# Optimization experiments

Hardware: AMD Instinct MI355X
Metric: run time of the kernel (lower is better)

Reference implementation:

```python
"""Hybrid decoder trunk: DEPTH pre-RMSNorm residual layers, each a single mixer sub-layer with two parallel token mixers
(native sparse attention and forgetting attention) on the same normalised input, Griffin-style sigmoid-gated merge,
one output projection, plain residual add, final RMSNorm.

Inputs:  x (BATCH, SEQ, D_MODEL) float32 plus per-layer stacked parameters (leading axis DEPTH).
Output:  (BATCH, SEQ, D_MODEL).
"""
import jax, jax.numpy as jnp
from jax import lax
import numpy as np

D_MODEL = 1024
BATCH = 32
SEQ = 2048
DEPTH = 4

HEAD_DIM = 64
NSA_HEADS = 16
NSA_GROUPS = 2
NSA_HPG = NSA_HEADS // NSA_GROUPS
NSA_WIDTH = NSA_HEADS * HEAD_DIM
CMP_BLOCK = 32
CMP_STRIDE = 16
CMP_HIDDEN = 2 * HEAD_DIM
SEL_BLOCK = 64
SEL_TOPK = 8
WINDOW = 512
SEL_Q_BLOCK = 64
FOX_HEADS = 16
FOX_WIDTH = FOX_HEADS * HEAD_DIM
Q_BLOCK = 128
ROPE_THETA = 10000.0
RMS_EPS = 1e-6
NEG_INF = -1e30
FORCED_SCORE = 1e4

SPLITS = (
    NSA_WIDTH,
    3 * 2 * NSA_GROUPS * HEAD_DIM,
    3 * NSA_HEADS,
    NSA_WIDTH,
    FOX_WIDTH,
    FOX_WIDTH,
    FOX_WIDTH,
    FOX_HEADS,
    FOX_WIDTH,
    2 * D_MODEL,
)
IN_COLS = sum(SPLITS)


def rms_norm(x, g):
    xf = x.astype(jnp.float32)
    y = xf * lax.rsqrt(jnp.mean(xf * xf, axis=-1, keepdims=True) + RMS_EPS)
    return (y * g.astype(jnp.float32)).astype(x.dtype)


def rope_tables(T, dtype):
    inv = ROPE_THETA ** (-jnp.arange(0, HEAD_DIM, 2, dtype=jnp.float32) / HEAD_DIM)
    ang = jnp.arange(T, dtype=jnp.float32)[:, None] * inv[None, :]
    return jnp.cos(ang).astype(dtype), jnp.sin(ang).astype(dtype)


def rope(x, cos, sin):
    d2 = HEAD_DIM // 2
    shape = (1, x.shape[1]) + (1,) * (x.ndim - 3) + (d2,)
    c, s = cos.reshape(shape), sin.reshape(shape)
    x1, x2 = x[..., :d2], x[..., d2:]
    return jnp.concatenate([x1 * c - x2 * s, x2 * c + x1 * s], axis=-1)


def masked_softmax(s, mask):
    p = jax.nn.softmax(jnp.where(mask, s, NEG_INF), axis=-1)
    return jnp.where(mask, p, 0.0)


def compress(k, pe, w1, w2):
    T = k.shape[1]
    n_cmp = (T - CMP_BLOCK) // CMP_STRIDE + 1
    idx = np.arange(n_cmp)[:, None] * CMP_STRIDE + np.arange(CMP_BLOCK)[None, :]
    blk = k[:, idx] + pe[None, None, :, None, :]
    hid = jax.nn.silu(jnp.einsum('bnlgd,ldh->bngh', blk, w1.reshape(CMP_BLOCK, HEAD_DIM, CMP_HIDDEN)))
    return jnp.einsum('bngh,hd->bngd', hid, w2)


def nsa_mixer(q, kv, gate_logits, pe_k, w1_k, w2_k, pe_v, w1_v, w2_v, cos, sin):
    B, T = q.shape[0], q.shape[1]
    G, HPG, D = NSA_GROUPS, NSA_HPG, HEAD_DIM
    scale = D ** -0.5
    q = q.reshape(B, T, NSA_HEADS, D)
    kv = kv.reshape(B, T, 6, G, D)
    k_c, v_c, k_s, v_s, k_w, v_w = [kv[:, :, i] for i in range(6)]
    t = jnp.arange(T)

    k_cmp = compress(k_c, pe_k, w1_k, w2_k)
    v_cmp = compress(v_c, pe_v, w1_v, w2_v)
    n_cmp = k_cmp.shape[1]
    qg = q.reshape(B, T, G, HPG, D)
    s_cmp = jnp.einsum('btghd,bngd->bghtn', qg, k_cmp).astype(jnp.float32) * scale
    blk_end = jnp.arange(n_cmp) * CMP_STRIDE + CMP_BLOCK - 1
    cmp_mask = blk_end[None, :] <= t[:, None]
    p_cmp = masked_softmax(s_cmp, cmp_mask)
    o_cmp = jnp.einsum('bghtn,bngd->btghd', p_cmp.astype(v_cmp.dtype), v_cmp)

    n_sel = T // SEL_BLOCK
    ci = np.arange(n_cmp)[:, None] * CMP_STRIDE
    sj = np.arange(n_sel)[None, :] * SEL_BLOCK
    overlap = jnp.asarray(((ci < sj + SEL_BLOCK) & (ci + CMP_BLOCK > sj)).astype(np.float32))
    imp = jnp.einsum('bghtn,nj->bgtj', p_cmp, overlap)
    sel_ids = jnp.arange(n_sel)
    cur = t // SEL_BLOCK
    forced = (sel_ids[None, :] == 0) | (sel_ids[None, :] == cur[:, None]) | (sel_ids[None, :] == cur[:, None] - 1)
    valid = sel_ids[None, :] * SEL_BLOCK <= t[:, None]
    score = jnp.where(forced, FORCED_SCORE, jnp.where(valid, imp, -1.0))
    k_top = min(SEL_TOPK, n_sel)
    _, sel_idx = lax.top_k(score, k_top)

    qr = rope(q, cos, sin).reshape(B, T, G, HPG, D)
    kb = rope(k_s, cos, sin).reshape(B, n_sel, SEL_BLOCK, G, D).transpose(0, 3, 1, 2, 4)
    vb = v_s.reshape(B, n_sel, SEL_BLOCK, G, D).transpose(0, 3, 1, 2, 4)
    n_qs = T // SEL_Q_BLOCK
    q_chunks = jnp.moveaxis(qr.reshape(B, n_qs, SEL_Q_BLOCK, G, HPG, D), 1, 0)
    idx_chunks = jnp.moveaxis(sel_idx.reshape(B, G, n_qs, SEL_Q_BLOCK, k_top), 2, 0)
    t_chunks = t.reshape(n_qs, SEL_Q_BLOCK)
    bi = jnp.arange(B)[:, None, None, None]
    gi = jnp.arange(G)[None, :, None, None]

    def sel_step(args):
        qc, ic, tc = args
        kg = kb[bi, gi, ic]
        vg = vb[bi, gi, ic]
        s = jnp.einsum('bqghd,bgqnld->bghqnl', qc, kg).astype(jnp.float32) * scale
        tok = ic[..., None] * SEL_BLOCK + jnp.arange(SEL_BLOCK)
        mask = (tok <= tc[None, None, :, None, None])[:, :, None]
        p = masked_softmax(s.reshape(B, G, HPG, SEL_Q_BLOCK, k_top * SEL_BLOCK),
                           mask.reshape(B, G, 1, SEL_Q_BLOCK, k_top * SEL_BLOCK))
        p = p.reshape(B, G, HPG, SEL_Q_BLOCK, k_top, SEL_BLOCK)
        return jnp.einsum('bghqnl,bgqnld->bqghd', p.astype(vg.dtype), vg)

    o_slc = lax.map(sel_step, (q_chunks, idx_chunks, t_chunks))
    o_slc = jnp.moveaxis(o_slc, 0, 1).reshape(B, T, G, HPG, D)

    kwp = jnp.pad(rope(k_w, cos, sin), ((0, 0), (WINDOW, 0), (0, 0), (0, 0)))
    vwp = jnp.pad(v_w, ((0, 0), (WINDOW, 0), (0, 0), (0, 0)))
    n_qw = T // Q_BLOCK
    qw_chunks = jnp.moveaxis(qr.reshape(B, n_qw, Q_BLOCK, G, HPG, D), 1, 0)
    starts = jnp.arange(n_qw, dtype=jnp.int32) * Q_BLOCK

    def win_step(args):
        qc, s0 = args
        kc = lax.dynamic_slice_in_dim(kwp, s0, WINDOW + Q_BLOCK, axis=1)
        vc = lax.dynamic_slice_in_dim(vwp, s0, WINDOW + Q_BLOCK, axis=1)
        tq = s0 + jnp.arange(Q_BLOCK)
        sk = s0 - WINDOW + jnp.arange(WINDOW + Q_BLOCK)
        mask = (sk[None, :] <= tq[:, None]) & (sk[None, :] > tq[:, None] - WINDOW) & (sk[None, :] >= 0)
        s = jnp.einsum('bqghd,bkgd->bghqk', qc, kc).astype(jnp.float32) * scale
        p = masked_softmax(s, mask)
        return jnp.einsum('bghqk,bkgd->bqghd', p.astype(vc.dtype), vc)

    o_win = lax.map(win_step, (qw_chunks, starts))
    o_win = jnp.moveaxis(o_win, 0, 1).reshape(B, T, G, HPG, D)

    g = jax.nn.sigmoid(gate_logits).reshape(B, T, 3, G, HPG)[..., None]
    o = g[:, :, 0] * o_cmp + g[:, :, 1] * o_slc + g[:, :, 2] * o_win
    return o.reshape(B, T, NSA_WIDTH)


def fox_mixer(q, k, v, f_logits, b_f):
    B, T = q.shape[0], q.shape[1]
    H, D = FOX_HEADS, HEAD_DIM
    scale = D ** -0.5
    q = q.reshape(B, T, H, D)
    k = k.reshape(B, T, H, D)
    v = v.reshape(B, T, H, D)
    log_f = jax.nn.log_sigmoid(f_logits.astype(jnp.float32) + b_f.astype(jnp.float32))
    F = jnp.cumsum(log_f, axis=1).transpose(0, 2, 1)
    n_q = T // Q_BLOCK
    q_chunks = jnp.moveaxis(q.reshape(B, n_q, Q_BLOCK, H, D), 1, 0)
    F_chunks = jnp.moveaxis(F.reshape(B, H, n_q, Q_BLOCK), 2, 0)
    starts = jnp.arange(n_q, dtype=jnp.int32) * Q_BLOCK
    key_pos = jnp.arange(T)

    def fox_step(args):
        qc, Fq, s0 = args
        s = jnp.einsum('bqhd,bkhd->bhqk', qc, k).astype(jnp.float32) * scale
        s = s + Fq[..., None] - F[:, :, None, :]
        mask = key_pos[None, :] <= (s0 + jnp.arange(Q_BLOCK))[:, None]
        p = masked_softmax(s, mask)
        return jnp.einsum('bhqk,bkhd->bqhd', p.astype(v.dtype), v)

    o = lax.map(fox_step, (q_chunks, F_chunks, starts))
    return jnp.moveaxis(o, 0, 1).reshape(B, T, FOX_WIDTH)


def setup_inputs(seed: int = 0) -> dict:
    key = jax.random.key(seed)
    ks = jax.random.split(key, 14)
    f32 = jnp.float32

    def nrm(k, shape, scale):
        return jax.random.normal(k, shape, f32) * scale

    return {
        'x': nrm(ks[0], (BATCH, SEQ, D_MODEL), 1.0),
        'norm_g': 1.0 + nrm(ks[1], (DEPTH, D_MODEL), 0.01),
        'w_in': nrm(ks[2], (DEPTH, D_MODEL, IN_COLS), D_MODEL ** -0.5),
        'b_forget': jax.random.uniform(ks[3], (DEPTH, FOX_HEADS), f32, 1.0, 5.0),
        'cmp_pe_k': nrm(ks[4], (DEPTH, CMP_BLOCK, HEAD_DIM), 0.1),
        'cmp_w1_k': nrm(ks[5], (DEPTH, CMP_BLOCK * HEAD_DIM, CMP_HIDDEN), (CMP_BLOCK * HEAD_DIM) ** -0.5),
        'cmp_w2_k': nrm(ks[6], (DEPTH, CMP_HIDDEN, HEAD_DIM), CMP_HIDDEN ** -0.5),
        'cmp_pe_v': nrm(ks[7], (DEPTH, CMP_BLOCK, HEAD_DIM), 0.1),
        'cmp_w1_v': nrm(ks[8], (DEPTH, CMP_BLOCK * HEAD_DIM, CMP_HIDDEN), (CMP_BLOCK * HEAD_DIM) ** -0.5),
        'cmp_w2_v': nrm(ks[9], (DEPTH, CMP_HIDDEN, HEAD_DIM), CMP_HIDDEN ** -0.5),
        'w_proj_nsa': nrm(ks[10], (DEPTH, NSA_WIDTH, D_MODEL), NSA_WIDTH ** -0.5),
        'w_proj_fox': nrm(ks[11], (DEPTH, FOX_WIDTH, D_MODEL), FOX_WIDTH ** -0.5),
        'w_out': nrm(ks[12], (DEPTH, D_MODEL, D_MODEL), D_MODEL ** -0.5),
        'final_g': 1.0 + nrm(ks[13], (D_MODEL,), 0.01),
    }


def reference(x, norm_g, w_in, b_forget, cmp_pe_k, cmp_w1_k, cmp_w2_k, cmp_pe_v, cmp_w1_v, cmp_w2_v,
              w_proj_nsa, w_proj_fox, w_out, final_g):
    T = x.shape[1]
    cos, sin = rope_tables(T, x.dtype)
    split_at = np.cumsum(SPLITS)[:-1].tolist()
    for l in range(DEPTH):
        h = rms_norm(x, norm_g[l])
        proj = jnp.einsum('btd,dc->btc', h, w_in[l])
        q_a, kv_a, g_a, z_a, q_b, k_b, v_b, f_b, z_b, merge = jnp.split(proj, split_at, axis=-1)
        y_a = nsa_mixer(q_a, kv_a, g_a, cmp_pe_k[l], cmp_w1_k[l], cmp_w2_k[l],
                        cmp_pe_v[l], cmp_w1_v[l], cmp_w2_v[l], cos, sin) * jax.nn.silu(z_a)
        y_b = fox_mixer(q_b, k_b, v_b, f_b, b_forget[l]) * jax.nn.silu(z_b)
        r_a, r_b = jnp.split(merge, 2, axis=-1)
        merged = (jax.nn.sigmoid(r_a) * jnp.einsum('btc,cd->btd', y_a, w_proj_nsa[l])
                  + jax.nn.sigmoid(r_b) * jnp.einsum('btc,cd->btd', y_b, w_proj_fox[l]))
        x = x + jnp.einsum('btd,de->bte', merged, w_out[l])
    return rms_norm(x, final_g)
```

## Files before the change

kernel.hip:

```cpp
#include <hip/hip_runtime.h>
#include <hip/hip_cooperative_groups.h>
#include <cstdio>
namespace cg = cooperative_groups;

typedef __attribute__((ext_vector_type(8))) __bf16 bf16x8;
typedef __attribute__((ext_vector_type(16))) float f32x16;
typedef __attribute__((ext_vector_type(4))) float f32x4;
typedef __attribute__((ext_vector_type(2))) float f32x2;
typedef unsigned short u16;

#define TSEQ 2048
#define DM 1024
#define INC 9024
#define INCP 9216
#define C_QA 0
#define C_KV 1024
#define C_GA 1792
#define C_ZA 1840
#define C_QB 2864
#define C_KB 3888
#define C_VB 4912
#define C_QR 4912
#define C_FB 5936
#define C_ZB 5952
// ... 471 lines not shown
    __syncthreads();
  }
}

__device__ void gemm2_phase(const Params& P, int layer, char* smem) {
  const int CT = P.NB * TSEQ;
  const int nM = CT >> 8, nN = 4;
  const u16* p_ya = P.ya; const u16* p_yb = P.yb; const u16* p_wa = P.WpaT; const u16* p_wb = P.WpbT;
  for (int i = 0;; i++) {
    GTile u;
    if (!g_next(i, gridDim.x, blockIdx.x, nM, nN, u)) break;
    const int tid = opaque_tid(), wid = tid >> 6, lane = tid & 63, wr = wid >> 2, wc = wid & 3, fr = lane & 15, fq = lane >> 4;
    f32x4 acc[8][4];
    g_zero(acc);
#pragma unroll 1
    for (int pass = 0; pass < 2; pass++) {
      const u16* Ap = (pass ? p_yb : p_ya) + (size_t)(u.pm * 256) * DM;
      const u16* Bp = (pass ? p_wb : p_wa) + (size_t)layer * DM * DM + (size_t)(u.pn * 256) * DM;
      g_kloop(Ap, Bp, DM, smem, acc, tid);
      __builtin_amdgcn_sched_barrier(0);
      if (pass == 0) {
        const int tid1 = opaque_tid(), wid1 = tid1 >> 6, lane1 = tid1 & 63, wr1 = wid1 >> 2, wc1 = wid1 & 3, fr1 = lane1 & 15, fq1 = lane1 >> 4;
        const u16* pp = P.proj + (size_t)(u.pm * 256 + wr1 * 128 + fr1) * INC + u.pn * 256 + wc1 * 64 + fq1 * 4;
#pragma unroll
        for (int m = 0; m < 8; m++) {
#pragma unroll
          for (int n = 0; n < 4; n++) {
            const uint2 ra = *(const uint2*)(pp + (size_t)(m * 16) * INC + C_RA + n * 16);
            const uint2 rb = *(const uint2*)(pp + (size_t)(m * 16) * INC + C_RB + n * 16);
            acc[m][n][0] *= (1.f + __expf(-bflo(rb.x))) / (1.f + __expf(-bflo(ra.x)));
            acc[m][n][1] *= (1.f + __expf(-bfhi(rb.x))) / (1.f + __expf(-bfhi(ra.x)));
            acc[m][n][2] *= (1.f + __expf(-bflo(rb.y))) / (1.f + __expf(-bflo(ra.y)));
            acc[m][n][3] *= (1.f + __expf(-bfhi(rb.y))) / (1.f + __expf(-bfhi(ra.y)));
          }
          __builtin_amdgcn_sched_barrier(0);
        }
      }
    }
    {
      const int tid2 = opaque_tid(), wid2 = tid2 >> 6, lane2 = tid2 & 63, wr2 = wid2 >> 2, wc2 = wid2 & 3, fr2 = lane2 & 15, fq2 = lane2 >> 4;
      const u16* pp = P.proj + (size_t)(u.pm * 256 + wr2 * 128 + fr2) * INC + u.pn * 256 + wc2 * 64 + fq2 * 4;
#pragma unroll
      for (int m = 0; m < 8; m++) {
#pragma unroll
        for (int n = 0; n < 4; n++) {
          const uint2 rb = *(const uint2*)(pp + (size_t)(m * 16) * INC + C_RB + n * 16);
          acc[m][n][0] *= sigmoidf_(bflo(rb.x)); acc[m][n][1] *= sigmoidf_(bfhi(rb.x));
          acc[m][n][2] *= sigmoidf_(bflo(rb.y)); acc[m][n][3] *= sigmoidf_(bfhi(rb.y));
        }
        __builtin_amdgcn_sched_barrier(0);
      }
      wave_store_rows(smem + wid2 * 16384, P.h + (size_t)(u.pm * 256 + wr2 * 128) * DM + u.pn * 256 + wc2 * 64, DM, acc, lane2);
    }
    __syncthreads();
  }
}

__device__ void gemm3_phase(const Params& P, int layer, int chunk, char* smem) {
  const int CT = P.NB * TSEQ;
  const int nM = CT >> 8, nN = 4;
  const float* xs = (layer == 0 ? P.x_in : P.out) + (size_t)chunk * CT * DM;
  float* xd = P.out + (size_t)chunk * CT * DM;
  for (int i = 0;; i++) {
    GTile u;
    if (!g_next(i, gridDim.x, blockIdx.x, nM, nN, u)) break;
    const int tid = opaque_tid(), wid = tid >> 6, lane = tid & 63, wr = wid >> 2, wc = wid & 3, fr = lane & 15, fq = lane >> 4;
    f32x4 acc[8][4];
    g_zero(acc);
    g_kloop(P.h + (size_t)(u.pm * 256) * DM, P.WoT + (size_t)layer * DM * DM + (size_t)(u.pn * 256) * DM, DM, smem, acc, tid);
    const size_t off = (size_t)(u.pm * 256 + wr * 128 + fr) * DM + u.pn * 256 + wc * 64 + fq * 4;
#pragma unroll
    for (int m = 0; m < 8; m++) {
#pragma unroll
      for (int n = 0; n < 4; n++) {
        const float4 xo = *(const float4*)(xs + off + (size_t)(m * 16) * DM + n * 16);
        *(float4*)(xd + off + (size_t)(m * 16) * DM + n * 16) =
            make_float4(xo.x + acc[m][n][0], xo.y + acc[m][n][1], xo.z + acc[m][n][2], xo.w + acc[m][n][3]);
      }
      __builtin_amdgcn_sched_barrier(0);
    }
  }
}

__device__ void pb_phase(const Params& P, int layer, char* smem_all) {
  const int tid_all = opaque_tid();
  const int half = tid_all >> 8, tid = tid_all & 255;
  char* smem = smem_all + half * 65536;
  const int lane = tid & 63, r = lane & 31, h = lane >> 5, w = tid >> 6;
  const int wm = w >> 1, wn = w & 1;
  const int nCmp = P.NB * 2;
  const int nScan = P.NB * 2;
  for (int it = blockIdx.x; it < nCmp + nScan; it += gridDim.x) {
    if (it < nCmp) {
      const int unit = it * 2 + half;
      const int bl = unit >> 2, g = (unit >> 1) & 1, kv = unit & 1;
      f32x16 acc[2][2];
      zero_acc(acc);
      ACmp af{P.proj + (size_t)bl * TSEQ * INC + C_KV + kv * 128 + g * 64};
      gemm_mainloop(af, P.W1T + (size_t)(layer * 2 + kv) * 128 * 2048, 2048, 2048, smem, acc, tid);
      const float* bp = P.bias1p + (size_t)((layer * 2 + kv) * 8) * 128;
#pragma unroll
      for (int ni = 0; ni < 2; ni++) {
        int hc = wn * 64 + ni * 32 + r;
        float b1 = 0.f;
#pragma unroll
        for (int q = 0; q < 8; q++) b1 += bp[q * 128 + hc];
#pragma unroll
        for (int mi = 0; mi < 2; mi++)
#pragma unroll
          for (int i = 0; i < 16; i++) {
            int n = wm * 64 + mi * 32 + 8 * (i >> 2) + 4 * h + (i & 3);
            float v = siluf_(acc[mi][ni][i] + b1);
            *(u16*)(smem + n * 256 + (((hc >> 3) ^ (n & 15)) << 4) + (hc & 7) * 2) = f2bf(v);
          }
      }
      __syncthreads();
      const u16* w2t = P.W2T + (size_t)(layer * 2 + kv) * 64 * 128;
      f32x16 o2[2];
#pragma unroll
      for (int dt = 0; dt < 2; dt++)
#pragma unroll
        for (int i = 0; i < 16; i++) o2[dt][i] = 0.f;
#pragma unroll
      for (int kk = 0; kk < 8; kk++) {
        int n = w * 32 + r;
        bf16x8 a = ldfrag(smem + n * 256 + (((kk * 2 + h) ^ (n & 15)) << 4));
#pragma unroll
        for (int dt = 0; dt < 2; dt++) {
          bf16x8 b = ldfrag(w2t + (size_t)(dt * 32 + r) * 128 + kk * 16 + h * 8);
          o2[dt] = mfma32(a, b, o2[dt]);
        }
      }
#pragma unroll
      for (int dt = 0; dt < 2; dt++) {
        int d = dt * 32 + r;
        if (kv == 0) {
#pragma unroll
          for (int i = 0; i < 16; i++) {
            int n = w * 32 + 8 * (i >> 2) + 4 * h + (i & 3);
            P.kcmp[((size_t)(bl * 2 + g) * 128 + n) * 64 + d] = f2bf(o2[dt][i]);
          }
        } else {
#pragma unroll
          for (int gq = 0; gq < 4; gq++) {
            int n0 = w * 32 + 8 * gq + 4 * h;
            uint2 o;
            o.x = pk2(o2[dt][gq * 4 + 0], o2[dt][gq * 4 + 1]);
            o.y = pk2(o2[dt][gq * 4 + 2], o2[dt][gq * 4 + 3]);
            *(uint2*)(P.vcmpt + ((size_t)(bl * 2 + g) * 64 + d) * 128 + n0) = o;
          }
        }
      }
      __syncthreads();
    } else {
      const int sidx = (it - nCmp) * 8 + (tid_all >> 6);
      const int bl = sidx >> 4, hh = sidx & 15;
      const float bf = P.b_forget[layer * 16 + hh];
      const float* fl = P.flog + ((size_t)bl * TSEQ + lane * 32) * 16 + hh;
      float loc = 0.f;
#pragma unroll 8
      for (int j = 0; j < 32; j++) {
        float x = fl[j * 16] + bf;
        float ls = (x >= 0.f) ? -log1pf(__expf(-x)) : (x - log1pf(__expf(x)));
        loc += ls;
      }
      float incl = loc;
#pragma unroll
      for (int o = 1; o < 64; o <<= 1) {
        float v = __shfl_up(incl, o);
        if (lane >= o) incl += v;
      }
      float run = incl - loc;
      float* fo = P.F2 + ((size_t)bl * 16 + hh) * TSEQ + lane * 32;
#pragma unroll 8
      for (int j = 0; j < 32; j++) {
        float x = fl[j * 16] + bf;
        float ls = (x >= 0.f) ? -log1pf(__expf(-x)) : (x - log1pf(__expf(x)));
        run += ls;
        fo[j] = -8.0f * run;
      }
    }
  }
}

__device__ void pc1_phase(const Params& P, char* smem) {
  const int tid = opaque_tid(),  lane = tid & 63, r = lane & 31, h = lane >> 5, w = tid >> 6;
  const int nItems = P.NB * 2 * 8;
  const float c1 = 0.125f * LOG2E;
  for (int it = blockIdx.x; it < nItems; it += gridDim.x) {
    const int qt = it & 7, g = (it >> 3) & 1, bl = it >> 4;
    __syncthreads();
#pragma unroll
    for (int j = 0; j < 2; j++) {
      int c = tid + 512 * j;
      {
        int n = c >> 3, ch = c & 7;
        uint4 v = *(const uint4*)(P.kcmp + ((size_t)(bl * 2 + g) * 128 + n) * 64 + ch * 8);
        *(uint4*)(smem + n * 128 + ((ch ^ ((n >> 1) & 7)) << 4)) = v;
      }
      {
        int d = c >> 4, ch = c & 15;
        uint4 v = *(const uint4*)(P.vcmpt + ((size_t)(bl * 2 + g) * 64 + d) * 128 + ch * 8);
        int sw = d & 31;
        *(uint2*)(smem + 16384 + d * 256 + (((2 * ch) ^ sw) << 3)) = make_uint2(v.x, v.y);
        *(uint2*)(smem + 16384 + d * 256 + (((2 * ch + 1) ^ sw) << 3)) = make_uint2(v.z, v.w);
      }
    }
    __syncthreads();
    const int qw_lo = qt * 256 + w * 32;
    const int qtok = qw_lo + r;
    const size_t rowg = (size_t)bl * TSEQ + qtok;
    const int tq = qtok - 31 - 64 * h;
    float sumacc[16], lastacc[16];
#pragma unroll
    for (int s = 0; s < 16; s++) { sumacc[s] = 0.f; lastacc[s] = 0.f; }
#pragma unroll 1
    for (int hh = 0; hh < 8; hh++) {
      const int head = g * 8 + hh;
      bf16x8 qf[4];
#pragma unroll
      for (int kk = 0; kk < 4; kk++) qf[kk] = ldfrag(P.proj + rowg * INC + C_QA + head * 64 + kk * 16 + h * 8);
      f32x16 s[4];
#pragma unroll
      for (int nt = 0; nt < 4; nt++) {
#pragma unroll
        for (int i = 0; i < 16; i++) s[nt][i] = 0.f;
#pragma unroll
        for (int kk = 0; kk < 4; kk++) {
          int row = nt * 32 + r;
          bf16x8 a = ldfrag(smem + row * 128 + (((kk * 2 + h) ^ ((row >> 1) & 7)) << 4));
          s[nt] = mfma32(a, qf[kk], s[nt]);
        }
        __builtin_amdgcn_sched_barrier(0);
      }
      float mx = -3.0e38f;
#pragma unroll
      for (int nt = 0; nt < 4; nt++)
#pragma unroll
// ... 157 lines not shown
                                       const float gate, char* lds, u16* stg, const int tid) {
  constexpr int NK = (MODE == 0) ? 2 : 1;
  const int lane = tid & 63, r32 = lane & 31, hi = lane >> 5; const int wid = __builtin_amdgcn_readfirstlane(tid >> 6);
  const unsigned lds0 = (unsigned)(uintptr_t)lds; float* wsf = (float*)(lds + A_LDS_WS) + wid * 64;
  const u16* ksrc = Kp + (long)lane * INC + wid * 8;
  const u16* vsrc = Vp + (long)(16 * (wid & 3) + (lane >> 2)) * INC + (wid >> 2) * 32 + (lane & 3) * 8;
  const float* fsrc = Fp + lane;
  const unsigned kdst = lds0 + A_LDS_K + wid * 1024, vdst = lds0 + A_LDS_V + wid * 1024, fdst = lds0 + A_LDS_F;
#define A_DMA_K(t, slot) do { a_glds16(ksrc + (long)(t) * 64 * INC, (unsigned)__builtin_amdgcn_readfirstlane(kdst + (slot))); \
    if (MODE == 0) a_glds4(fsrc + (t) * 64, (unsigned)__builtin_amdgcn_readfirstlane(fdst + ((t) & 3) * 256)); } while (0)
#define A_DMA_V(t, slot) a_glds16(vsrc + (long)(t) * 64 * INC, (unsigned)__builtin_amdgcn_readfirstlane(vdst + (slot)))
  const a_lds_cptr vp0 = (a_lds_cptr)lds + A_LDS_V + ((lane >> 4) & 1) * 32 + (lane & 3) * 8 + (4 * hi + ((lane & 15) >> 2)) * 64;
  const a_lds_cptr kp0 = (a_lds_cptr)lds + A_LDS_K + hi * 1024 + r32 * 16;
  const char* fb0 = lds + A_LDS_F;
  A_DMA_K(0, 0); A_DMA_V(0, 0); A_DMA_K(1, A_SLOTB);
  bf16x8 qr[4];
#pragma unroll
  for (int d0 = 0; d0 < 4; ++d0) qr[d0] = ldfrag(Qw + (long)r32 * qp + d0 * 16 + hi * 8);
  float mhat = 0.f, l_reg = 0.f; f32x16 o[2];
#pragma unroll
  for (int r = 0; r < 16; ++r) { o[0][r] = 0.f; o[1][r] = 0.f; }
  const f32x16 zero16 = {0.f, 0.f, 0.f, 0.f, 0.f, 0.f, 0.f, 0.f, 0.f, 0.f, 0.f, 0.f, 0.f, 0.f, 0.f, 0.f};
  bool resc = false;
  f32x16 pA0, pA1, pB0, pB1; bf16x8 kf[8]; a_s16x4 vlo[8], vhi[8]; a_u32x4 pw0, pw1, pw2, pw3;
  int sl_prev = 0, sl_cur = 0, sl_next = A_SLOTB;
#define A_ROT() do { sl_prev = sl_cur; sl_cur = sl_next; sl_next = (sl_next == 2 * A_SLOTB) ? 0 : sl_next + A_SLOTB; } while (0)
#define A_EX(v) __builtin_amdgcn_exp2f(__builtin_fmaf((v), A_C2, nmh))
#define A_RESC() do { if (resc) { _Pragma("unroll") for (int d_ = 0; d_ < 2; ++d_) _Pragma("unroll") for (int r = 0; r < 16; ++r) o[d_][r] *= wsf[a_crow(r, hi)]; } } while (0)
  A_DMA_K(2, 2 * A_SLOTB);
  a_wait_bar<1 + 2 * NK>();
  _Pragma("unroll") for (int d0 = 0; d0 < 4; ++d0) a_kload2(kf, kp0, d0);
  pA0 = A_MFMA(kf[0], qr[0], zero16); pA1 = A_MFMA(kf[1], qr[0], zero16); pA0 = A_MFMA(kf[2], qr[1], pA0); pA1 = A_MFMA(kf[3], qr[1], pA1);
  pA0 = A_MFMA(kf[4], qr[2], pA0); pA1 = A_MFMA(kf[5], qr[2], pA1); pA0 = A_MFMA(kf[6], qr[3], pA0); pA1 = A_MFMA(kf[7], qr[3], pA1);
  if (MODE == 0) a_bias(pA0, pA1, fb0, hi);
  if (MODE == 2 || NT == 4) a_mask<MODE>(pA0, pA1, key00, qabs, hi);
  { const float rm = a_rowmax(pA0, pA1); mhat = __builtin_fmaxf(rm * A_C2, -1.0e30f); const float nmh = -mhat;
#pragma unroll
    for (int r = 0; r < 16; ++r) { pA0[r] = A_EX(pA0[r]); pA1[r] = A_EX(pA1[r]); } }
  a_wait_bar<0>();
  A_DMA_K(3, 0); A_DMA_V(1, A_SLOTB); A_ROT();
  _Pragma("unroll") for (int d0 = 0; d0 < 4; ++d0) a_kload2(kf, kp0 + sl_cur, d0);
  a_wait_bar<NK + 1>();
#define A_PKW(P, i) a_cvtpk(P[i], P[i + 1])
#define A_PAF(k) __builtin_bit_cast(bf16x8, pw##k)
#define A_VFR(i) __builtin_bit_cast(bf16x8, __builtin_shufflevector(vlo[i], vhi[i], 0, 1, 2, 3, 4, 5, 6, 7))
#define A_VRD(i) do { vlo[i] = a_vtr(vp_ + (((i) >> 2) * 4096 + ((i) & 3) * 1024)); vhi[i] = a_vtr(vp_ + (((i) >> 2) * 4096 + ((i) & 3) * 1024 + 512)); } while (0)
#define A_KRD(G, d0) do { if (G) { a_kload2(kf, kp0 + sl_next, d0); A_SBAR(); } } while (0)
#define A_GAPA(MF, a0, a1, a2, a3, W0, W1, PW) do { MF; sacc += a0; sacc += a1; sacc += a2; sacc += a3; W0; W1; A_PIN(PW); A_PIN(sacc); A_SBAR(); } while (0)
#define A_GAPB(MF, X, i) do { MF; X[i] = A_EX(X[i]); X[i + 1] = A_EX(X[i + 1]); X[i + 2] = A_EX(X[i + 2]); X[i + 3] = A_EX(X[i + 3]); A_PIN(X); A_SBAR(); } while (0)
#define A_STEP(C0, C1, P0, P1, t, MASK, GK, GV, GL) do { A_SBAR(); \
    const a_lds_cptr vp_ = vp0 + sl_prev; \
    A_VRD(0); A_SBAR(); float sacc = P0[0] + P0[1]; \
                      A_GAPA(C0 = A_MFMA(kf[0], qr[0], zero16), P0[2], P0[3], P0[4], P0[5],     pw0[0] = A_PKW(P0, 0),  pw0[1] = A_PKW(P0, 2),  pw0); \
    A_VRD(4); A_SBAR(); A_GAPA(C1 = A_MFMA(kf[1], qr[0], zero16), P0[6], P0[7], P0[8], P0[9],     pw0[2] = A_PKW(P0, 4),  pw0[3] = A_PKW(P0, 6),  pw0); \
    A_VRD(1); A_SBAR(); A_GAPA(C0 = A_MFMA(kf[2], qr[1], C0),    P0[10], P0[11], P0[12], P0[13], pw1[0] = A_PKW(P0, 8),  pw1[1] = A_PKW(P0, 10), pw1); \
    A_VRD(5); A_SBAR(); A_GAPA(C1 = A_MFMA(kf[3], qr[1], C1),    P0[14], P0[15], P1[0], P1[1],   pw1[2] = A_PKW(P0, 12), pw1[3] = A_PKW(P0, 14), pw1); \
    A_VRD(2); A_SBAR(); A_GAPA(C0 = A_MFMA(kf[4], qr[2], C0),    P1[2], P1[3], P1[4], P1[5],     pw2[0] = A_PKW(P1, 0),  pw2[1] = A_PKW(P1, 2),  pw2); \
    A_VRD(6); A_SBAR(); A_GAPA(C1 = A_MFMA(kf[5], qr[2], C1),    P1[6], P1[7], P1[8], P1[9],     pw2[2] = A_PKW(P1, 4),  pw2[3] = A_PKW(P1, 6),  pw2); \
    A_VRD(3); A_SBAR(); A_GAPA(C0 = A_MFMA(kf[6], qr[3], C0),    P1[10], P1[11], P1[12], P1[13], pw3[0] = A_PKW(P1, 8),  pw3[1] = A_PKW(P1, 10), pw3); \
    A_VRD(7); A_SBAR(); A_GAPA(C1 = A_MFMA(kf[7], qr[3], C1),    P1[14], P1[15], 0.f, 0.f,       pw3[2] = A_PKW(P1, 12), pw3[3] = A_PKW(P1, 14), pw3); \
    l_reg += sacc; \
    if (GK) A_DMA_K((t) + 3, sl_cur); if (GV) A_DMA_V((t) + 1, sl_next); \
    if (MODE == 0) a_bias(C0, C1, fb0 + ((t) & 3) * 256, hi); \
    if (MASK) a_mask<MODE>(C0, C1, key00 + (t) * 64, qabs, hi); \
    const bool selb_ = (MODE != 1) || (((selm >> ((t) & 31)) & 1u) != 0u); \
    { float rmx = a_rowmax(C0, C1) * A_C2; if (!selb_) rmx = -INFINITY; resc = false; \
      if (__builtin_expect(__any((rmx - mhat) > A_THR), 0)) { const float mnew = __builtin_fmaxf(mhat, rmx); \
          const float f = __builtin_amdgcn_exp2f(mhat - mnew); mhat = mnew; l_reg *= f; if (hi == 0) wsf[r32] = f; resc = true; } } \
    const float nmh = selb_ ? -mhat : -INFINITY; A_SBAR(); \
    A_GAPB(o[0] = A_MFMA(A_PAF(0), A_VFR(0), o[0]), C0, 0);              A_GAPB(o[1] = A_MFMA(A_PAF(0), A_VFR(4), o[1]), C0, 4); \
    A_KRD(GL, 0); A_GAPB(o[0] = A_MFMA(A_PAF(1), A_VFR(1), o[0]), C0, 8);  A_KRD(GL, 1); A_GAPB(o[1] = A_MFMA(A_PAF(1), A_VFR(5), o[1]), C0, 12); \
    A_KRD(GL, 2); A_GAPB(o[0] = A_MFMA(A_PAF(2), A_VFR(2), o[0]), C1, 0);  A_KRD(GL, 3); A_GAPB(o[1] = A_MFMA(A_PAF(2), A_VFR(6), o[1]), C1, 4); \
    A_GAPB(o[0] = A_MFMA(A_PAF(3), A_VFR(3), o[0]), C1, 8);              A_GAPB(o[1] = A_MFMA(A_PAF(3), A_VFR(7), o[1]), C1, 12); \
    } while (0)
  int t = 1;
  if (MODE != 2) {
    for (; t + 5 < NT; t += 2) {
      A_STEP(pB0, pB1, pA0, pA1, t, false, true, true, true);     a_wait_bar<NK + 1>(); A_RESC(); A_ROT();
      A_STEP(pA0, pA1, pB0, pB1, t + 1, false, true, true, true); a_wait_bar<NK + 1>(); A_RESC(); A_ROT();
    }
  }
#define A_ENDW(tt) do { if ((tt) + 3 < NT) { a_wait_bar<NK + 1>(); } else if ((tt) + 2 < NT) { a_wait_bar<1>(); } else { a_wait_bar<0>(); } } while (0)
  for (; t + 1 < NT; t += 2) {
    A_STEP(pB0, pB1, pA0, pA1, t, true, (t + 3 < NT), (t + 1 < NT), (t + 1 < NT));         A_ENDW(t);     A_RESC(); A_ROT();
    A_STEP(pA0, pA1, pB0, pB1, t + 1, true, (t + 4 < NT), (t + 2 < NT), (t + 2 < NT));     A_ENDW(t + 1); A_RESC(); A_ROT();
  }
  A_STEP(pB0, pB1, pA0, pA1, NT - 1, true, false, false, false); A_RESC();
  { float sacc = pB0[0] + pB0[1];
#pragma unroll
    for (int r = 2; r < 16; ++r) sacc += pB0[r];
#pragma unroll
    for (int r = 0; r < 16; ++r) sacc += pB1[r];
    l_reg += sacc;
    pw0 = (a_u32x4){A_PKW(pB0, 0), A_PKW(pB0, 2), A_PKW(pB0, 4), A_PKW(pB0, 6)}; pw1 = (a_u32x4){A_PKW(pB0, 8), A_PKW(pB0, 10), A_PKW(pB0, 12), A_PKW(pB0, 14)};
    pw2 = (a_u32x4){A_PKW(pB1, 0), A_PKW(pB1, 2), A_PKW(pB1, 4), A_PKW(pB1, 6)}; pw3 = (a_u32x4){A_PKW(pB1, 8), A_PKW(pB1, 10), A_PKW(pB1, 12), A_PKW(pB1, 14)};
    const a_lds_cptr vp_ = vp0 + sl_cur; _Pragma("unroll") for (int i = 0; i < 8; ++i) A_VRD(i);
    o[0] = A_MFMA(A_PAF(0), A_VFR(0), o[0]); o[1] = A_MFMA(A_PAF(0), A_VFR(4), o[1]); o[0] = A_MFMA(A_PAF(1), A_VFR(1), o[0]); o[1] = A_MFMA(A_PAF(1), A_VFR(5), o[1]);
    o[0] = A_MFMA(A_PAF(2), A_VFR(2), o[0]); o[1] = A_MFMA(A_PAF(2), A_VFR(6), o[1]); o[0] = A_MFMA(A_PAF(3), A_VFR(3), o[0]); o[1] = A_MFMA(A_PAF(3), A_VFR(7), o[1]); }
  { auto rr = __builtin_amdgcn_permlane32_swap(__float_as_uint(l_reg), __float_as_uint(l_reg), false, false); l_reg = __uint_as_float(rr[0]) + __uint_as_float(rr[1]); }
  if (hi == 0) wsf[32 + r32] = gate / l_reg;
  asm volatile("s_waitcnt lgkmcnt(0)" ::: "memory");
  float rli[16];
#pragma unroll
  for (int r = 0; r < 16; ++r) rli[r] = wsf[32 + a_crow(r, hi)];
#pragma unroll
  for (int r = 0; r < 16; ++r) { const int orow = a_crow(r, hi);
#pragma unroll
    for (int d0 = 0; d0 < 2; ++d0) stg[orow * 64 + d0 * 32 + r32] = f2bf(o[d0][r] * rli[r]); }
  asm volatile("s_waitcnt lgkmcnt(0)\n\ts_barrier" ::: "memory");
#undef A_DMA_K
#undef A_DMA_V
#undef A_ROT
#undef A_EX
#undef A_RESC
#undef A_PKW
#undef A_PAF
#undef A_VFR
#undef A_VRD
#undef A_KRD
#undef A_ENDW
#undef A_GAPA
#undef A_GAPB
#undef A_STEP
}

__device__ void pc2_phase(const Params& P, int layer, int chunk, char* smem, int* s_item) {
  const int perq = 2 * P.NB * 16;
  const int nItems = 8 * perq;
  unsigned* ctr = P.ctr + (chunk * 4 + layer);
  while (true) {
    const int tid = opaque_tid(), lane = tid & 63, r32 = lane & 31, w = tid >> 6;
    __syncthreads();
    if (tid == 0) *s_item = (int)atomicAdd(ctr, 1u);
    __syncthreads();
    const int it = *s_item;
    if (it >= nItems) break;
    const int qt = 7 - it / perq;
    const int rem = it % perq;
    const int type = rem & 1;
    const int bh = rem >> 1;
    const int bl = bh >> 4, head = bh & 15;
    const int q0w = qt * 256 + w * 32;
    const int qabs = q0w + r32;
    const size_t rowq = (size_t)bl * TSEQ + qabs;
    const size_t roww = (size_t)bl * TSEQ + q0w;
    const u16* pb_ = P.proj + (size_t)bl * TSEQ * INC;
    u16* stg = (u16*)(smem + A_LDS_OST) + w * 4096;
    const int er = lane >> 3, ec = (lane & 7) * 8;
    if (type == 0) {
      a_unit<0>(pb_ + roww * 0 + (size_t)q0w * INC + C_QB + head * 64, INC, pb_ + C_KB + head * 64, pb_ + C_VB + head * 64,
                P.F2 + (size_t)(bl * 16 + head) * TSEQ, 4 * qt + 4, 0, qabs, 0u, 1.0f, smem, stg, tid);
#pragma unroll
      for (int i = 0; i < 4; i++) {
        const int row = i * 8 + er;
        const uint4 ov = *(const uint4*)(stg + row * 64 + ec);
        const uint4 zz = *(const uint4*)(pb_ + (size_t)(q0w + row) * INC + C_ZB + head * 64 + ec);
        uint4 y;
        y.x = pk2(bflo(ov.x) * siluf_(bflo(zz.x)), bfhi(ov.x) * siluf_(bfhi(zz.x)));
        y.y = pk2(bflo(ov.y) * siluf_(bflo(zz.y)), bfhi(ov.y) * siluf_(bfhi(zz.y)));
        y.z = pk2(bflo(ov.z) * siluf_(bflo(zz.z)), bfhi(ov.z) * siluf_(bfhi(zz.z)));
        y.w = pk2(bflo(ov.w) * siluf_(bflo(zz.w)), bfhi(ov.w) * siluf_(bfhi(zz.w)));
        *(uint4*)(P.yb + (roww + row) * DM + head * 64 + ec) = y;
      }
    } else {
      const int g = head >> 3;
      const unsigned selm = P.sel[(size_t)(bl * 2 + g) * TSEQ + qabs];
      const float g1 = sigmoidf_(bf2f(P.proj[rowq * INC + C_GA + 16 + head]));
      const float g2 = sigmoidf_(bf2f(P.proj[rowq * INC + C_GA + 32 + head]));
      const u16* qw = P.qr + roww * DM + head * 64;
      a_unit<1>(qw, DM, pb_ + C_KV + 256 + g * 64, pb_ + C_KV + 384 + g * 64, nullptr, 4 * qt + 4, 0, qabs, selm, g1, smem, stg, tid);
      const int klo = (4 * qt - 8) > 0 ? (4 * qt - 8) : 0;
      a_unit<2>(qw, DM, pb_ + (size_t)(klo * 64) * INC + C_KV + 512 + g * 64, pb_ + (size_t)(klo * 64) * INC + C_KV + 640 + g * 64, nullptr,
                4 * qt + 4 - klo, klo * 64, qabs, 0u, g2, smem, stg + 2048, tid);
#pragma unroll
      for (int i = 0; i < 4; i++) {
        const int row = i * 8 + er;
        const uint4 o1 = *(const uint4*)(stg + row * 64 + ec);
        const uint4 o2 = *(const uint4*)(stg + 2048 + row * 64 + ec);
        const uint4 zz = *(const uint4*)(pb_ + (size_t)(q0w + row) * INC + C_ZA + head * 64 + ec);
        u16* yp = P.ya + (roww + row) * DM + head * 64 + ec;
        const uint4 oc = *(const uint4*)yp;
        uint4 y;
        y.x = pk2((bflo(o1.x) + bflo(o2.x) + bflo(oc.x)) * siluf_(bflo(zz.x)), (bfhi(o1.x) + bfhi(o2.x) + bfhi(oc.x)) * siluf_(bfhi(zz.x)));
        y.y = pk2((bflo(o1.y) + bflo(o2.y) + bflo(oc.y)) * siluf_(bflo(zz.y)), (bfhi(o1.y) + bfhi(o2.y) + bfhi(oc.y)) * siluf_(bfhi(zz.y)));
        y.z = pk2((bflo(o1.z) + bflo(o2.z) + bflo(oc.z)) * siluf_(bflo(zz.z)), (bfhi(o1.z) + bfhi(o2.z) + bfhi(oc.z)) * siluf_(bfhi(zz.z)));
        y.w = pk2((bflo(o1.w) + bflo(o2.w) + bflo(oc.w)) * siluf_(bflo(zz.w)), (bfhi(o1.w) + bfhi(o2.w) + bfhi(oc.w)) * siluf_(bfhi(zz.w)));
        *(uint4*)yp = y;
      }
    }
  }
}

__device__ __forceinline__ void grid_bar(unsigned* ctr, unsigned& epoch) {
  asm volatile("s_waitcnt vmcnt(0) lgkmcnt(0)" ::: "memory");
  __syncthreads();
  epoch += gridDim.x;
  if (threadIdx.x == 0) {
    __builtin_amdgcn_fence(__ATOMIC_RELEASE, "agent");
    asm volatile("s_waitcnt vmcnt(0)" ::: "memory");
    __hip_atomic_fetch_add(ctr, 1u, __ATOMIC_RELAXED, __HIP_MEMORY_SCOPE_AGENT);
    while (__hip_atomic_load(ctr, __ATOMIC_RELAXED, __HIP_MEMORY_SCOPE_AGENT) < epoch) __builtin_amdgcn_s_sleep(2);
    __builtin_amdgcn_fence(__ATOMIC_ACQUIRE, "agent");
    asm volatile("s_waitcnt vmcnt(0)" ::: "memory");
  }
  __syncthreads();
}

__global__ void __launch_bounds__(NTHREADS, 2) mega_kernel(Params P) {
  __shared__ __attribute__((aligned(1024))) char smem[131072];
  cg::grid_group grid = cg::this_grid();
  const int CT = P.NB * TSEQ;
  unsigned epoch = 0u;
  phase0(P, smem);
  grid.sync();
  for (int chunk = 0; chunk < P.nchunk; chunk++) {
    for (int layer = 0; layer < 4; layer++) {
      const float* xs = (layer == 0 ? P.x_in : P.out) + (size_t)chunk * CT * DM;
      norm_phase(xs, P.norm_g + layer * DM, P.h, CT);
      if (layer == 0 && chunk > 0) final_norm_phase(P.out, P.final_g, (chunk - 1) * CT, CT);
      grid_bar(P.ctr + 48, epoch);
      gemm1_phase(P, layer, smem);
      grid_bar(P.ctr + 48, epoch);
      pb_phase(P, layer, smem);
      grid_bar(P.ctr + 48, epoch);
      pc1_phase(P, smem);
      grid_bar(P.ctr + 48, epoch);
      pc2_phase(P, layer, chunk, smem, (int*)(smem + 120000));
      grid_bar(P.ctr + 48, epoch);
      gemm2_phase(P, layer, smem);
      grid_bar(P.ctr + 48, epoch);
      gemm3_phase(P, layer, chunk, smem);
      grid_bar(P.ctr + 48, epoch);
    }
  }
  final_norm_phase(P.out, P.final_g, (P.nchunk - 1) * CT, CT);
}

static inline size_t al256(size_t x) { return (x + 255) & ~(size_t)255; }

extern "C" void kernel_launch(void* const* d_in, const int* in_sizes, int n_in, void* d_out, int out_size,
                              void* d_ws, size_t ws_size, hipStream_t stream) {
  (void)in_sizes; (void)n_in; (void)out_size;
  Params P{};
  P.x_in = (const float*)d_in[0]; P.norm_g = (const float*)d_in[1]; P.w_in = (const float*)d_in[2];
  P.b_forget = (const float*)d_in[3];
  P.pe_k = (const float*)d_in[4]; P.w1_k = (const float*)d_in[5]; P.w2_k = (const float*)d_in[6];
  P.pe_v = (const float*)d_in[7]; P.w1_v = (const float*)d_in[8]; P.w2_v = (const float*)d_in[9];
  P.w_pa = (const float*)d_in[10]; P.w_pb = (const float*)d_in[11]; P.w_out = (const float*)d_in[12];
  P.final_g = (const float*)d_in[13];
  P.out = (float*)d_out;
  int NB = 16;
  char* base = (char*)d_ws;
  for (;;) {
    const size_t CT = (size_t)NB * TSEQ;
    size_t off = 0;
    auto take = [&](size_t bytes) { size_t o = off; off = al256(off + bytes); return o; };
    size_t oWin = take((size_t)4 * INCP * DM * 2), oWpa = take((size_t)4 * DM * DM * 2), oWpb = take((size_t)4 * DM * DM * 2),
           oWo = take((size_t)4 * DM * DM * 2), oW1 = take((size_t)8 * 128 * 2048 * 2), oW2 = take((size_t)8 * 64 * 128 * 2),
           oB1 = take((size_t)64 * 128 * 4), oRc = take((size_t)TSEQ * 32 * 4), oRs = take((size_t)TSEQ * 32 * 4),
           oH = take(CT * DM * 2), oProj = take(CT * INC * 2 + 4096), oVbt = take(CT * DM * 2),
           oVst = take(CT * 128 * 2), oVwt = take(CT * 128 * 2), oFl = take(CT * 16 * 4), oF2 = take(CT * 16 * 4),
           oKc = take((size_t)NB * 2 * 128 * 64 * 2), oVc = take((size_t)NB * 2 * 64 * 128 * 2), oSel = take(CT * 2 * 4),
           oYa = take(CT * DM * 2), oYb = take(CT * DM * 2), oCtr = take(256);
    if (off > ws_size && NB > 1) { NB >>= 1; continue; }
    P.WinT = (u16*)(base + oWin); P.WpaT = (u16*)(base + oWpa); P.WpbT = (u16*)(base + oWpb); P.WoT = (u16*)(base + oWo);
    P.W1T = (u16*)(base + oW1); P.W2T = (u16*)(base + oW2); P.bias1p = (float*)(base + oB1);
    P.ropec = (float*)(base + oRc); P.ropes = (float*)(base + oRs);
    P.h = (u16*)(base + oH); P.proj = (u16*)(base + oProj); P.qr = (u16*)(base + oVbt);
    P.vst = (u16*)(base + oVst); P.vwt = (u16*)(base + oVwt); P.flog = (float*)(base + oFl); P.F2 = (float*)(base + oF2);
    P.kcmp = (u16*)(base + oKc); P.vcmpt = (u16*)(base + oVc); P.sel = (unsigned*)(base + oSel);
    P.ya = (u16*)(base + oYa); P.yb = (u16*)(base + oYb); P.ctr = (unsigned*)(base + oCtr);
    break;
  }
  P.NB = NB; P.nchunk = 32 / NB;
  static int grid_blocks = 0;
  if (!grid_blocks) {
    int dev = 0, cus = 0, per_cu = 0;
    hipGetDevice(&dev);
    hipDeviceGetAttribute(&cus, hipDeviceAttributeMultiprocessorCount, dev);
    hipOccupancyMaxActiveBlocksPerMultiprocessor(&per_cu, mega_kernel, NTHREADS, 0);
    if (per_cu > 1) per_cu = 1;
    if (per_cu < 1) per_cu = 1;
    grid_blocks = cus * per_cu;
  }
  void* args[] = {&P};
  hipError_t e = hipLaunchCooperativeKernel((void*)mega_kernel, dim3(grid_blocks), dim3(NTHREADS), args, 0, stream);
  if (e != hipSuccess) fprintf(stderr, "cooperative launch failed: %s (grid %d)\n", hipGetErrorString(e), grid_blocks);
}
```

Baseline: 16.92 ms.

## Overlap compression GEMM with forgetting-attention items and split pc2 by type

Moves the compressed-KV MLP work out of the scan phase into a dynamically scheduled work queue shared with the forgetting-attention items, which now run in their own phase before pc1. The NSA items run after pc1 in a separate pass, each pass with its own atomic counter. This adds one grid barrier per layer and raises LDS to 160 KB. It also skips some per-step masking in one attention mode for interior tiles. The intent is to balance load and shorten the critical phases, but the larger LDS allocation may cut occupancy below the launch bound of 2 blocks per CU.

```diff
diff --git a/kernel.hip b/kernel.hip
--- a/kernel.hip
+++ b/kernel.hip
@@ -577,78 +577,80 @@
   }
 }
 
-__device__ void pb_phase(const Params& P, int layer, char* smem_all) {
-  const int tid_all = opaque_tid();
+__device__ __forceinline__ void compress_item(const Params& P, const int layer, const int it, char* smem_all, const int tid_all) {
   const int half = tid_all >> 8, tid = tid_all & 255;
   char* smem = smem_all + half * 65536;
   const int lane = tid & 63, r = lane & 31, h = lane >> 5, w = tid >> 6;
   const int wm = w >> 1, wn = w & 1;
-  const int nCmp = P.NB * 2;
+  const int unit = it * 2 + half;
+  const int bl = unit >> 2, g = (unit >> 1) & 1, kv = unit & 1;
+  f32x16 acc[2][2];
+  zero_acc(acc);
+  ACmp af{P.proj + (size_t)bl * TSEQ * INC + C_KV + kv * 128 + g * 64};
+  gemm_mainloop(af, P.W1T + (size_t)(layer * 2 + kv) * 128 * 2048, 2048, 2048, smem, acc, tid);
+  const float* bp = P.bias1p + (size_t)((layer * 2 + kv) * 8) * 128;
+#pragma unroll
+  for (int ni = 0; ni < 2; ni++) {
+    int hc = wn * 64 + ni * 32 + r;
+    float b1 = 0.f;
+#pragma unroll
+    for (int q = 0; q < 8; q++) b1 += bp[q * 128 + hc];
+#pragma unroll
+    for (int mi = 0; mi < 2; mi++)
+#pragma unroll
+      for (int i = 0; i < 16; i++) {
+        int n = wm * 64 + mi * 32 + 8 * (i >> 2) + 4 * h + (i & 3);
+        float v = siluf_(acc[mi][ni][i] + b1);
+        *(u16*)(smem + n * 256 + (((hc >> 3) ^ (n & 15)) << 4) + (hc & 7) * 2) = f2bf(v);
+      }
+  }
+  __syncthreads();
+  const u16* w2t = P.W2T + (size_t)(layer * 2 + kv) * 64 * 128;
+  f32x16 o2[2];
+#pragma unroll
+  for (int dt = 0; dt < 2; dt++)
+#pragma unroll
+    for (int i = 0; i < 16; i++) o2[dt][i] = 0.f;
+#pragma unroll
+  for (int kk = 0; kk < 8; kk++) {
+    int n = w * 32 + r;
+    bf16x8 a = ldfrag(smem + n * 256 + (((kk * 2 + h) ^ (n & 15)) << 4));
+#pragma unroll
+    for (int dt = 0; dt < 2; dt++) {
+      bf16x8 b = ldfrag(w2t + (size_t)(dt * 32 + r) * 128 + kk * 16 + h * 8);
+      o2[dt] = mfma32(a, b, o2[dt]);
+    }
+  }
+#pragma unroll
+  for (int dt = 0; dt < 2; dt++) {
+    int d = dt * 32 + r;
+    if (kv == 0) {
+#pragma unroll
+      for (int i = 0; i < 16; i++) {
+        int n = w * 32 + 8 * (i >> 2) + 4 * h + (i & 3);
+        P.kcmp[((size_t)(bl * 2 + g) * 128 + n) * 64 + d] = f2bf(o2[dt][i]);
+      }
+    } else {
+#pragma unroll
+      for (int gq = 0; gq < 4; gq++) {
+        int n0 = w * 32 + 8 * gq + 4 * h;
+        uint2 o;
+        o.x = pk2(o2[dt][gq * 4 + 0], o2[dt][gq * 4 + 1]);
+        o.y = pk2(o2[dt][gq * 4 + 2], o2[dt][gq * 4 + 3]);
+        *(uint2*)(P.vcmpt + ((size_t)(bl * 2 + g) * 64 + d) * 128 + n0) = o;
+      }
+    }
+  }
+  __syncthreads();
+}
+
+__device__ void pb_phase(const Params& P, int layer, char* smem_all) {
+  const int tid_all = opaque_tid();
+  const int lane = tid_all & 63;
   const int nScan = P.NB * 2;
-  for (int it = blockIdx.x; it < nCmp + nScan; it += gridDim.x) {
-    if (it < nCmp) {
-      const int unit = it * 2 + half;
-      const int bl = unit >> 2, g = (unit >> 1) & 1, kv = unit & 1;
-      f32x16 acc[2][2];
-      zero_acc(acc);
-      ACmp af{P.proj + (size_t)bl * TSEQ * INC + C_KV + kv * 128 + g * 64};
-      gemm_mainloop(af, P.W1T + (size_t)(layer * 2 + kv) * 128 * 2048, 2048, 2048, smem, acc, tid);
-      const float* bp = P.bias1p + (size_t)((layer * 2 + kv) * 8) * 128;
-#pragma unroll
-      for (int ni = 0; ni < 2; ni++) {
-        int hc = wn * 64 + ni * 32 + r;
-        float b1 = 0.f;
-#pragma unroll
-        for (int q = 0; q < 8; q++) b1 += bp[q * 128 + hc];
-#pragma unroll
-        for (int mi = 0; mi < 2; mi++)
-#pragma unroll
-          for (int i = 0; i < 16; i++) {
-            int n = wm * 64 + mi * 32 + 8 * (i >> 2) + 4 * h + (i & 3);
-            float v = siluf_(acc[mi][ni][i] + b1);
-            *(u16*)(smem + n * 256 + (((hc >> 3) ^ (n & 15)) << 4) + (hc & 7) * 2) = f2bf(v);
-          }
-      }
-      __syncthreads();
-      const u16* w2t = P.W2T + (size_t)(layer * 2 + kv) * 64 * 128;
-      f32x16 o2[2];
-#pragma unroll
-      for (int dt = 0; dt < 2; dt++)
-#pragma unroll
-        for (int i = 0; i < 16; i++) o2[dt][i] = 0.f;
-#pragma unroll
-      for (int kk = 0; kk < 8; kk++) {
-        int n = w * 32 + r;
-        bf16x8 a = ldfrag(smem + n * 256 + (((kk * 2 + h) ^ (n & 15)) << 4));
-#pragma unroll
-        for (int dt = 0; dt < 2; dt++) {
-          bf16x8 b = ldfrag(w2t + (size_t)(dt * 32 + r) * 128 + kk * 16 + h * 8);
-          o2[dt] = mfma32(a, b, o2[dt]);
-        }
-      }
-#pragma unroll
-      for (int dt = 0; dt < 2; dt++) {
-        int d = dt * 32 + r;
-        if (kv == 0) {
-#pragma unroll
-          for (int i = 0; i < 16; i++) {
-            int n = w * 32 + 8 * (i >> 2) + 4 * h + (i & 3);
-            P.kcmp[((size_t)(bl * 2 + g) * 128 + n) * 64 + d] = f2bf(o2[dt][i]);
-          }
-        } else {
-#pragma unroll
-          for (int gq = 0; gq < 4; gq++) {
-            int n0 = w * 32 + 8 * gq + 4 * h;
-            uint2 o;
-            o.x = pk2(o2[dt][gq * 4 + 0], o2[dt][gq * 4 + 1]);
-            o.y = pk2(o2[dt][gq * 4 + 2], o2[dt][gq * 4 + 3]);
-            *(uint2*)(P.vcmpt + ((size_t)(bl * 2 + g) * 64 + d) * 128 + n0) = o;
-          }
-        }
-      }
-      __syncthreads();
-    } else {
-      const int sidx = (it - nCmp) * 8 + (tid_all >> 6);
+  for (int it = blockIdx.x; it < nScan; it += gridDim.x) {
+    {
+      const int sidx = it * 8 + (tid_all >> 6);
       const int bl = sidx >> 4, hh = sidx & 15;
       const float bf = P.b_forget[layer * 16 + hh];
       const float* fl = P.flog + ((size_t)bl * TSEQ + lane * 32) * 16 + hh;
@@ -972,8 +974,8 @@
   }
 #define A_ENDW(tt) do { if ((tt) + 3 < NT) { a_wait_bar<NK + 1>(); } else if ((tt) + 2 < NT) { a_wait_bar<1>(); } else { a_wait_bar<0>(); } } while (0)
   for (; t + 1 < NT; t += 2) {
-    A_STEP(pB0, pB1, pA0, pA1, t, true, (t + 3 < NT), (t + 1 < NT), (t + 1 < NT));         A_ENDW(t);     A_RESC(); A_ROT();
-    A_STEP(pA0, pA1, pB0, pB1, t + 1, true, (t + 4 < NT), (t + 2 < NT), (t + 2 < NT));     A_ENDW(t + 1); A_RESC(); A_ROT();
+    A_STEP(pB0, pB1, pA0, pA1, t, (MODE != 2 || t < 4 || t + 4 >= NT), (t + 3 < NT), (t + 1 < NT), (t + 1 < NT));             A_ENDW(t);     A_RESC(); A_ROT();
+    A_STEP(pA0, pA1, pB0, pB1, t + 1, (MODE != 2 || t + 1 < 4 || t + 5 >= NT), (t + 4 < NT), (t + 2 < NT), (t + 2 < NT));     A_ENDW(t + 1); A_RESC(); A_ROT();
   }
   A_STEP(pB0, pB1, pA0, pA1, NT - 1, true, false, false, false); A_RESC();
   { float sacc = pB0[0] + pB0[1];
@@ -1014,21 +1016,23 @@
 #undef A_STEP
 }
 
-__device__ void pc2_phase(const Params& P, int layer, int chunk, char* smem, int* s_item) {
-  const int perq = 2 * P.NB * 16;
-  const int nItems = 8 * perq;
-  unsigned* ctr = P.ctr + (chunk * 4 + layer);
+__device__ void pc2_phase(const Params& P, int layer, int chunk, char* smem, int* s_item, const int which) {
+  const int perq = P.NB * 16;
+  const int nCmp = which ? 0 : P.NB * 2;
+  const int nItems = nCmp + 8 * perq;
+  unsigned* ctr = P.ctr + (chunk * 4 + layer) + which * 16;
   while (true) {
     const int tid = opaque_tid(), lane = tid & 63, r32 = lane & 31, w = tid >> 6;
     __syncthreads();
     if (tid == 0) *s_item = (int)atomicAdd(ctr, 1u);
     __syncthreads();
-    const int it = *s_item;
-    if (it >= nItems) break;
+    const int it0 = *s_item;
+    if (it0 >= nItems) break;
+    if (it0 < nCmp) { compress_item(P, layer, it0, smem, tid); continue; }
+    const int it = it0 - nCmp;
     const int qt = 7 - it / perq;
-    const int rem = it % perq;
-    const int type = rem & 1;
-    const int bh = rem >> 1;
+    const int bh = it % perq;
+    const int type = which;
     const int bl = bh >> 4, head = bh & 15;
     const int q0w = qt * 256 + w * 32;
     const int qabs = q0w + r32;
@@ -1097,7 +1101,7 @@
 }
 
 __global__ void __launch_bounds__(NTHREADS, 2) mega_kernel(Params P) {
-  __shared__ __attribute__((aligned(1024))) char smem[131072];
+  __shared__ __attribute__((aligned(1024))) char smem[163840];
   cg::grid_group grid = cg::this_grid();
   const int CT = P.NB * TSEQ;
   unsigned epoch = 0u;
@@ -1113,9 +1117,11 @@
       grid_bar(P.ctr + 48, epoch);
       pb_phase(P, layer, smem);
       grid_bar(P.ctr + 48, epoch);
+      pc2_phase(P, layer, chunk, smem, (int*)(smem + 140000), 0);
+      grid_bar(P.ctr + 48, epoch);
       pc1_phase(P, smem);
       grid_bar(P.ctr + 48, epoch);
-      pc2_phase(P, layer, chunk, smem, (int*)(smem + 120000));
+      pc2_phase(P, layer, chunk, smem, (int*)(smem + 140000), 1);
       grid_bar(P.ctr + 48, epoch);
       gemm2_phase(P, layer, smem);
       grid_bar(P.ctr + 48, epoch);
```

New measurement: 16.69 ms. No clear change (-1.3%).
